# Optimization experiments

Measured on AMD Instinct MI355X. Metric: run time of the kernel, lower is better.

## Reference

```python
"""Two layers of a chunk-causal hybrid streaming-encoder trunk (Hymba-style parallel head groups).

Per layer:
  x = x + W_out [ FoX(xn) || MultiScalePool(xn) ],   xn = RMSNorm(x), one combined input projection
  x = x + MemCrossAttn(RMSNorm(x), RMSNorm(mem))      (4 heads, QK-norm, 256 memory tokens)
  x = x + SwiGLU(RMSNorm(x))
Inputs:  x (BATCH, SEQ, D_MODEL), mem (BATCH, 256, D_MODEL), per-layer parameters stacked on a leading DEPTH axis.
Output:  (BATCH, SEQ, D_MODEL).
"""
import jax, jax.numpy as jnp
from jax import lax

D_MODEL = 1024
BATCH = 8
SEQ = 8192
DEPTH = 2

MEM_LEN = 256
FOX_HEADS = 8
FOX_HEAD_DIM = 64
FOX_WIDTH = FOX_HEADS * FOX_HEAD_DIM
POOL_WIDTH = D_MODEL - FOX_WIDTH
POOL_WINDOWS = (2, 4, 8, 16)
POOL_GROUPS = len(POOL_WINDOWS)
POOL_GROUP_DIM = POOL_WIDTH // POOL_GROUPS
IN_COLS = 3 * FOX_WIDTH + POOL_WIDTH + FOX_HEADS
MEM_HEADS = 4
MEM_HEAD_DIM = 128
MEM_WIDTH = MEM_HEADS * MEM_HEAD_DIM
D_FF = ((-(-8 * D_MODEL // 3) + 255) // 256) * 256
Q_BLOCK = 128
EPS = 1e-6


def rmsnorm(x, g):
    xf = x.astype(jnp.float32)
    y = xf * lax.rsqrt(jnp.mean(xf * xf, axis=-1, keepdims=True) + EPS)
    return (y * g.astype(jnp.float32)).astype(x.dtype)


def forgetting_attention(q, k, v, f_logit):
    """q,k,v: (B,H,S,Dh) (q,k already RMS-normalised); f_logit: (B,H,S).
    logit[t,s] = q_t.k_s/sqrt(Dh) + sum_{s<j<=t} log f_j, s <= t."""
    c = jnp.cumsum(jax.nn.log_sigmoid(f_logit.astype(jnp.float32)), axis=-1)
    scale = FOX_HEAD_DIM ** -0.5
    S = q.shape[2]
    outs = []
    for start in range(0, S, Q_BLOCK):
        end = start + Q_BLOCK
        qb = q[:, :, start:end]
        kb = k[:, :, :end]
        vb = v[:, :, :end]
        s = jnp.einsum('bhqd,bhkd->bhqk', qb, kb, preferred_element_type=jnp.float32) * scale
        s = s + c[:, :, start:end, None] - c[:, :, None, :end]
        qpos = start + jnp.arange(Q_BLOCK)
        kpos = jnp.arange(end)
        s = jnp.where(kpos[None, :] <= qpos[:, None], s, -jnp.inf)
        p = jax.nn.softmax(s, axis=-1)
        outs.append(jnp.einsum('bhqk,bhkd->bhqd', p.astype(vb.dtype), vb))
    return jnp.concatenate(outs, axis=2)


def multiscale_pool(p, w_pool, pool_scale):
    """p: (B,S,POOL_WIDTH). Group g: trailing mean over POOL_WINDOWS[g] frames minus the frame,
    then a per-group linear map and per-channel scale."""
    B, S, _ = p.shape
    pf = p.astype(jnp.float32).reshape(B, S, POOL_GROUPS, POOL_GROUP_DIM)
    cs = jnp.concatenate([jnp.zeros((B, 1, POOL_GROUPS, POOL_GROUP_DIM), jnp.float32),
                          jnp.cumsum(pf, axis=1)], axis=1)
    t = jnp.arange(S)
    outs = []
    for g, w in enumerate(POOL_WINDOWS):
        csg = cs[:, :, g]
        lower = jnp.pad(csg, ((0, 0), (w - 1, 0), (0, 0)))[:, :S]
        cnt = jnp.minimum(t + 1, w).astype(jnp.float32)[None, :, None]
        mixed = (csg[:, 1:] - lower) / cnt - pf[:, :, g]
        outs.append(jnp.einsum('bsc,cd->bsd', mixed, w_pool[g].astype(jnp.float32)))
    y = jnp.concatenate(outs, axis=-1) * pool_scale.astype(jnp.float32)
    return y.astype(p.dtype)


def head_split(t, n_heads, head_dim):
    B, S, _ = t.shape
    return t.reshape(B, S, n_heads, head_dim)


def setup_inputs(seed: int = 0) -> dict:
    key = jax.random.key(seed)
    ks = jax.random.split(key, 24)
    f32 = jnp.float32
    D = D_MODEL

    def nrm(k, shape, fan_in):
        return jax.random.normal(k, shape, f32) * (fan_in ** -0.5)

    def gain(k, shape):
        return 1.0 + 0.05 * jax.random.normal(k, shape, f32)

    return {
        "x": jax.random.normal(ks[0], (BATCH, SEQ, D), f32),
        "mem": jax.random.normal(ks[1], (BATCH, MEM_LEN, D), f32),
        "g_mix": gain(ks[2], (DEPTH, D)),
        "w_in": nrm(ks[3], (DEPTH, D, IN_COLS), D),
        "b_forget": 3.0 + 0.5 * jax.random.normal(ks[4], (DEPTH, FOX_HEADS), f32),
        "g_q_fox": gain(ks[5], (DEPTH, FOX_HEAD_DIM)),
        "g_k_fox": gain(ks[6], (DEPTH, FOX_HEAD_DIM)),
        "w_pool": nrm(ks[7], (DEPTH, POOL_GROUPS, POOL_GROUP_DIM, POOL_GROUP_DIM), POOL_GROUP_DIM),
        "pool_scale": gain(ks[8], (DEPTH, POOL_WIDTH)),
        "w_out": nrm(ks[9], (DEPTH, D, D), D),
        "g_mem_q": gain(ks[10], (DEPTH, D)),
        "g_mem_kv": gain(ks[11], (DEPTH, D)),
        "w_mem_q": nrm(ks[12], (DEPTH, D, MEM_WIDTH), D),
        "w_mem_kv": nrm(ks[13], (DEPTH, D, 2 * MEM_WIDTH), D),
        "g_q_mem": gain(ks[14], (DEPTH, MEM_HEAD_DIM)),
        "g_k_mem": gain(ks[15], (DEPTH, MEM_HEAD_DIM)),
        "w_mem_out": nrm(ks[16], (DEPTH, MEM_WIDTH, D), MEM_WIDTH),
        "g_ffn": gain(ks[17], (DEPTH, D)),
        "w_gate_up": nrm(ks[18], (DEPTH, D, 2 * D_FF), D),
        "w_down": nrm(ks[19], (DEPTH, D_FF, D), D_FF),
    }


def reference(x, mem, g_mix, w_in, b_forget, g_q_fox, g_k_fox, w_pool, pool_scale, w_out,
              g_mem_q, g_mem_kv, w_mem_q, w_mem_kv, g_q_mem, g_k_mem, w_mem_out,
              g_ffn, w_gate_up, w_down):
    B, S, _ = x.shape
    h = x
    for l in range(DEPTH):
        xn = rmsnorm(h, g_mix[l])
        z = jnp.einsum('bsd,dc->bsc', xn, w_in[l])
        q = z[..., :FOX_WIDTH]
        k = z[..., FOX_WIDTH:2 * FOX_WIDTH]
        v = z[..., 2 * FOX_WIDTH:3 * FOX_WIDTH]
        p_in = z[..., 3 * FOX_WIDTH:3 * FOX_WIDTH + POOL_WIDTH]
        f_logit = z[..., 3 * FOX_WIDTH + POOL_WIDTH:] + b_forget[l]
        q = rmsnorm(head_split(q, FOX_HEADS, FOX_HEAD_DIM), g_q_fox[l]).transpose(0, 2, 1, 3)
        k = rmsnorm(head_split(k, FOX_HEADS, FOX_HEAD_DIM), g_k_fox[l]).transpose(0, 2, 1, 3)
        v = head_split(v, FOX_HEADS, FOX_HEAD_DIM).transpose(0, 2, 1, 3)
        fox = forgetting_attention(q, k, v, f_logit.transpose(0, 2, 1))
        fox = fox.transpose(0, 2, 1, 3).reshape(B, S, FOX_WIDTH)
        pool = multiscale_pool(p_in, w_pool[l], pool_scale[l])
        h = h + jnp.einsum('bsc,cd->bsd', jnp.concatenate([fox, pool], axis=-1), w_out[l])

        hn = rmsnorm(h, g_mem_q[l])
        mn = rmsnorm(mem, g_mem_kv[l])
        mq = rmsnorm(head_split(jnp.einsum('bsd,dc->bsc', hn, w_mem_q[l]), MEM_HEADS, MEM_HEAD_DIM), g_q_mem[l])
        mkv = jnp.einsum('bmd,dc->bmc', mn, w_mem_kv[l])
        mk = rmsnorm(head_split(mkv[..., :MEM_WIDTH], MEM_HEADS, MEM_HEAD_DIM), g_k_mem[l])
        mv = head_split(mkv[..., MEM_WIDTH:], MEM_HEADS, MEM_HEAD_DIM)
        sc = jnp.einsum('bshd,bmhd->bhsm', mq, mk, preferred_element_type=jnp.float32) * (MEM_HEAD_DIM ** -0.5)
        pm = jax.nn.softmax(sc, axis=-1).astype(mv.dtype)
        mo = jnp.einsum('bhsm,bmhd->bshd', pm, mv).reshape(B, S, MEM_WIDTH)
        h = h + jnp.einsum('bsc,cd->bsd', mo, w_mem_out[l])

        hn = rmsnorm(h, g_ffn[l])
        gu = jnp.einsum('bsd,df->bsf', hn, w_gate_up[l])
        act = jax.nn.silu(gu[..., :D_FF]) * gu[..., D_FF:]
        h = h + jnp.einsum('bsf,fd->bsd', act, w_down[l])
    return h
```

## Files before the change

### kernel.hip

```cpp
#include <hip/hip_runtime.h>
#include <hip/hip_cooperative_groups.h>
#include <cstdio>
#include <cstdint>
#include <cstddef>
namespace pg8 {
#define PG8_LAS __attribute__((address_space(3)))
typedef unsigned short bf16_t;
typedef short bf16x8 __attribute__((ext_vector_type(8)));
typedef float f32x4 __attribute__((ext_vector_type(4)));
typedef unsigned u32x4 __attribute__((ext_vector_type(4)));
constexpr int BM = 256, BK = 64, HALF = 128, HTB = HALF * BK * 2  , STAGE_BYTES = 8 * HTB, NXCD = 8, WGM = 8;

__host__ __device__ __forceinline__ int lds_byte(int r, int c) { const int st = (r >> 4) * 2 + (c >> 5), rr = r & 15, cc = c & 31, ob = rr * 64 + cc * 2; return st * 1024 + (ob ^ (((ob >> 9) & 1) << 5)); }
__host__ __device__ __forceinline__ void stage_rc(int b, int& R, int& C) { const int st = b / 1024, sb = b % 1024, swz = sb ^ (((sb >> 9) & 1) << 5); R = (st >> 1) * 16 + swz / 64; C = (st & 1) * 32 + (swz % 64) / 2; }
__host__ __device__ __forceinline__ int perm32(int rho) { const int n = rho >> 4, i = rho & 15; return 8 * (i >> 2) + 4 * n + (i & 3); }

struct Unit { int pm, pn; };
struct Gemm { const bf16_t* A; const bf16_t* Bt; int M, N, K; };

struct StaticOrder {
    int nM, nN, nwg, G, c;
    __host__ __device__ void init(int M, int N, int G_, int c_) { nM = M / BM; nN = N / BM; nwg = nM * nN; G = G_; c = c_; }
    __host__ __device__ bool next(int i, Unit& u) const {
        const long L = (long)i * G + c; if (L >= nwg) return false;
        int wgid = (int)L; { const int q = nwg / NXCD, r = nwg % NXCD, xcd = wgid % NXCD, off = wgid / NXCD; wgid = (xcd < r ? xcd * (q + 1) : r * (q + 1) + (xcd - r) * q) + off; }
        const int nig = WGM * nN, gid = wgid / nig, fm = gid * WGM, gsz = (nM - fm) < WGM ? (nM - fm) : WGM;
        u.pm = fm + ((wgid % nig) % gsz); u.pn = (wgid % nig) / gsz; return true;
    }
    __device__ __forceinline__ void a_ready(const Unit&) const {}
    __device__ __forceinline__ void done(const Unit&) const {}
};

__device__ __forceinline__ unsigned cvt_pk_bf16(float lo, float hi) { unsigned r; asm volatile("v_cvt_pk_bf16_f32 %0, %1, %2" : "=v"(r) : "v"(lo), "v"(hi)); return r; }
typedef unsigned u32x2 __attribute__((ext_vector_type(2)));
constexpr float RMS_EPS = 1e-6f;
constexpr float LOG2E = 1.4426950408889634f;
__device__ __forceinline__ void epi_bar() { asm volatile("s_waitcnt lgkmcnt(0)\n\ts_barrier" ::: "memory"); }
__device__ __forceinline__ float sum4(f32x4 a) { return (a[0] + a[1]) + (a[2] + a[3]); }
__device__ __forceinline__ float sumsq4(f32x4 v) { return (v[0] * v[0] + v[1] * v[1]) + (v[2] * v[2] + v[3] * v[3]); }
__device__ __forceinline__ float rstd_row(const float* ssq, int row) {
    const f32x4* p = (const f32x4*)(ssq + (size_t)row * 16);
    const f32x4 a = p[0], b = p[1], c = p[2], d = p[3];
    return __builtin_amdgcn_rsqf(((sum4(a) + sum4(b)) + (sum4(c) + sum4(d))) * (1.0f / 1024.0f) + RMS_EPS);
}
__device__ __forceinline__ void rstd_to_lds(const float* ssq, int row0, PG8_LAS float* RS) {
    const int t = threadIdx.x; if (t < 256) RS[t] = rstd_row(ssq, row0 + t);
}
__device__ __forceinline__ u32x4 pack8(f32x4 a, f32x4 b) { u32x4 w; w.x = cvt_pk_bf16(a[0], a[1]); w.y = cvt_pk_bf16(a[2], a[3]); w.z = cvt_pk_bf16(b[0], b[1]); w.w = cvt_pk_bf16(b[2], b[3]); return w; }
__device__ __forceinline__ float log2sigmoid(float x) { return LOG2E * (fminf(x, 0.f) - log1pf(expf(-fabsf(x)))); }

struct EpiResid {
    static constexpr bool PERM = false, AFTER_DRAIN = false;
    const float* base; float* out; bf16_t* hb; float* ssq;
    __device__ __forceinline__ void operator()(const f32x4 (&acc)[2][2][4][2], const Unit& u, int wr, int wc, int fr, int fq) const {
        const int col0 = u.pn * BM + wc * 32 + 4 * fq;
#pragma unroll
        for (int ai = 0; ai < 2; ++ai)
#pragma unroll
            for (int m = 0; m < 4; ++m) {
                const int row = u.pm * BM + ai * HALF + wr * 64 + m * 16 + fr; const size_t off = (size_t)row * 1024 + col0; float s = 0.f;
#pragma unroll
                for (int bj = 0; bj < 2; ++bj)
#pragma unroll
                    for (int n = 0; n < 2; ++n) {
                        const f32x4 bs = *(const f32x4*)(base + off + bj * HALF + n * 16); const f32x4 o = bs + acc[ai][bj][m][n];
                        *(f32x4*)(out + off + bj * HALF + n * 16) = o; s += sumsq4(o);
                        u32x2 w; w.x = cvt_pk_bf16(o[0], o[1]); w.y = cvt_pk_bf16(o[2], o[3]); *(u32x2*)(hb + off + bj * HALF + n * 16) = w; }
                s += __shfl_xor(s, 16); s += __shfl_xor(s, 32);
                if (fq == 0) ssq[(size_t)row * 16 + u.pn * 4 + wc] = s;
                if (m & 1) asm volatile("" ::: "memory");
            }
    }
};

struct EpiInProj {
    static constexpr bool PERM = true, AFTER_DRAIN = false;
    const float* ssq; bf16_t *Q, *K, *V, *P; float* LF; const float *gq, *gk, *bfg; PG8_LAS float* X; float qscale;
    __device__ __forceinline__ void operator()(const f32x4 (&acc)[2][2][4][2], const Unit& u, int wr, int wc, int fr, int fq) const {
        const int pn = u.pn, rl0 = wr * 64 + fr; PG8_LAS float* RS = X + 2048;
        rstd_to_lds(ssq, u.pm * BM, RS);
        if (pn < 4) {
#pragma unroll
            for (int ai = 0; ai < 2; ++ai)
#pragma unroll
                for (int m = 0; m < 4; ++m)
#pragma unroll
                    for (int bj = 0; bj < 2; ++bj) { float s = sumsq4(acc[ai][bj][m][0]) + sumsq4(acc[ai][bj][m][1]);
                        s += __shfl_xor(s, 16); s += __shfl_xor(s, 32);
                        if (fq == 0) X[(ai * HALF + rl0 + m * 16) * 8 + bj * 4 + wc] = s; }
        }
        epi_bar();
        if (pn < 4) {
            const float* g = (pn < 2) ? gq : gk; const float extra = (pn < 2) ? qscale : 1.0f; bf16_t* O = (pn < 2) ? Q : K;
            const int dcol = (wc & 1) * 32 + 8 * fq; const f32x4 g0 = *(const f32x4*)(g + dcol) * extra, g1 = *(const f32x4*)(g + dcol + 4) * extra;
            const int colb = (pn & 1) * 256 + wc * 32 + 8 * fq;
#pragma unroll
            for (int ai = 0; ai < 2; ++ai)
#pragma unroll
                for (int m = 0; m < 4; ++m) { const int rl = ai * HALF + rl0 + m * 16; bf16_t* rowp = O + (size_t)(u.pm * BM + rl) * 512 + colb; const float rsv = RS[rl];
#pragma unroll
                    for (int bj = 0; bj < 2; ++bj) { const float hs = X[rl * 8 + bj * 4 + (wc & 2)] + X[rl * 8 + bj * 4 + (wc & 2) + 1];
                        const float sc = rsv * __builtin_amdgcn_rsqf(hs * rsv * rsv * (1.0f / 64.0f) + RMS_EPS);
                        *(u32x4*)(rowp + bj * HALF) = pack8(acc[ai][bj][m][0] * sc * g0, acc[ai][bj][m][1] * sc * g1); }
                    asm volatile("" ::: "memory"); }
        } else if (pn < 8) {
            bf16_t* O = (pn < 6) ? V : P; const int colb = (pn & 1) * 256 + wc * 32 + 8 * fq;
#pragma unroll
            for (int ai = 0; ai < 2; ++ai)
#pragma unroll
                for (int m = 0; m < 4; ++m) { bf16_t* rowp = O + (size_t)(u.pm * BM + ai * HALF + rl0 + m * 16) * 512 + colb; const float rsv = RS[ai * HALF + rl0 + m * 16];
#pragma unroll
                    for (int bj = 0; bj < 2; ++bj) *(u32x4*)(rowp + bj * HALF) = pack8(acc[ai][bj][m][0] * rsv, acc[ai][bj][m][1] * rsv);
                    asm volatile("" ::: "memory"); }
        } else {
            if (wc == 0 && fq == 0) {
                const f32x4 b0 = *(const f32x4*)(bfg), b1 = *(const f32x4*)(bfg + 4);
#pragma unroll
                for (int ai = 0; ai < 2; ++ai)
#pragma unroll
                    for (int m = 0; m < 4; ++m) { float* lp = LF + (size_t)(u.pm * BM + ai * HALF + rl0 + m * 16) * 8; const float rsv = RS[ai * HALF + rl0 + m * 16];
                        const f32x4 z0 = acc[ai][0][m][0] * rsv + b0, z1 = acc[ai][0][m][1] * rsv + b1;
                        *(f32x4*)(lp) = (f32x4){log2sigmoid(z0[0]), log2sigmoid(z0[1]), log2sigmoid(z0[2]), log2sigmoid(z0[3])};
                        *(f32x4*)(lp + 4) = (f32x4){log2sigmoid(z1[0]), log2sigmoid(z1[1]), log2sigmoid(z1[2]), log2sigmoid(z1[3])}; }
            }
        }
    }
};

template <int MODE> struct EpiHead128 {
    static constexpr bool PERM = true, AFTER_DRAIN = false;
    const float* ssq; bf16_t* O; bf16_t* O2; const float* g; PG8_LAS float* X; float oscale;
    __device__ __forceinline__ void operator()(const f32x4 (&acc)[2][2][4][2], const Unit& u, int wr, int wc, int fr, int fq) const {
        const int pn = u.pn, rl0 = wr * 64 + fr; PG8_LAS float* RS = X + 2048;
        if (MODE == 0) rstd_to_lds(ssq, u.pm * BM, RS);
        if (MODE == 0 || pn < 2) {
#pragma unroll
            for (int ai = 0; ai < 2; ++ai)
#pragma unroll
                for (int m = 0; m < 4; ++m)
#pragma unroll
                    for (int bj = 0; bj < 2; ++bj) { float s = sumsq4(acc[ai][bj][m][0]) + sumsq4(acc[ai][bj][m][1]);
                        s += __shfl_xor(s, 16); s += __shfl_xor(s, 32);
                        if (fq == 0) X[(ai * HALF + rl0 + m * 16) * 8 + bj * 4 + wc] = s; }
            epi_bar();
            const int d0 = wc * 32 + 8 * fq; const f32x4 g0 = *(const f32x4*)(g + d0) * oscale, g1 = *(const f32x4*)(g + d0 + 4) * oscale;
#pragma unroll
            for (int ai = 0; ai < 2; ++ai)
#pragma unroll
                for (int m = 0; m < 4; ++m) { const int rl = ai * HALF + rl0 + m * 16; const float rsv = (MODE == 0) ? RS[rl] : 1.0f;
#pragma unroll
                    for (int bj = 0; bj < 2; ++bj) { const f32x4 xs = *(const PG8_LAS f32x4*)(X + rl * 8 + bj * 4);
                        const float sc = rsv * __builtin_amdgcn_rsqf(sum4(xs) * rsv * rsv * (1.0f / 128.0f) + RMS_EPS);
                        bf16_t* dst = (MODE == 0) ? O + (size_t)(u.pm * BM + rl) * 512 + pn * 256 + bj * HALF + d0
                                                  : O + ((size_t)(u.pm * 4 + 2 * pn + bj) * 256 + rl) * 128 + d0;
                        *(u32x4*)dst = pack8(acc[ai][bj][m][0] * sc * g0, acc[ai][bj][m][1] * sc * g1); }
                    asm volatile("" ::: "memory"); }
        } else {
            const int d0 = wc * 32 + 8 * fq;
#pragma unroll
            for (int ai = 0; ai < 2; ++ai)
#pragma unroll
                for (int m = 0; m < 4; ++m) { const int rl = ai * HALF + rl0 + m * 16;
#pragma unroll
                    for (int bj = 0; bj < 2; ++bj) { bf16_t* dst = O2 + ((size_t)(u.pm * 4 + 2 * (pn - 2) + bj) * 128 + d0) * 256 + rl;
                        const u32x4 w = pack8(acc[ai][bj][m][0], acc[ai][bj][m][1]);
                        dst[0 * 256] = (bf16_t)(w.x & 0xffffu); dst[1 * 256] = (bf16_t)(w.x >> 16); dst[2 * 256] = (bf16_t)(w.y & 0xffffu); dst[3 * 256] = (bf16_t)(w.y >> 16);
                        dst[4 * 256] = (bf16_t)(w.z & 0xffffu); dst[5 * 256] = (bf16_t)(w.z >> 16); dst[6 * 256] = (bf16_t)(w.w & 0xffffu); dst[7 * 256] = (bf16_t)(w.w >> 16); }
                    asm volatile("" ::: "memory"); }
        }
    }
};

struct EpiSwiglu {
    static constexpr bool PERM = true, AFTER_DRAIN = false;
    const float* ssq; bf16_t* ACT; PG8_LAS float* X;
    __device__ __forceinline__ static f32x4 swi(f32x4 gt, f32x4 up) { f32x4 r;
#pragma unroll
        for (int j = 0; j < 4; ++j) { const float e = __builtin_amdgcn_exp2f(-LOG2E * gt[j]); r[j] = gt[j] * __builtin_amdgcn_rcpf(1.0f + e) * up[j]; }
        return r; }
    __device__ __forceinline__ void operator()(const f32x4 (&acc)[2][2][4][2], const Unit& u, int wr, int wc, int fr, int fq) const {
        const int rl0 = wr * 64 + fr, colb = u.pn * 128 + wc * 32 + 8 * fq; PG8_LAS float* RS = X + 2048;
        rstd_to_lds(ssq, u.pm * BM, RS); epi_bar();
#pragma unroll
        for (int ai = 0; ai < 2; ++ai)
#pragma unroll
            for (int m = 0; m < 4; ++m) { const int row = u.pm * BM + ai * HALF + rl0 + m * 16; const float rs = RS[ai * HALF + rl0 + m * 16];
                const f32x4 a0 = swi(acc[ai][0][m][0] * rs, acc[ai][1][m][0] * rs), a1 = swi(acc[ai][0][m][1] * rs, acc[ai][1][m][1] * rs);
                *(u32x4*)(ACT + (size_t)row * 2816 + colb) = pack8(a0, a1); asm volatile("" ::: "memory"); }
    }
};

struct RangeOrder {
    int nN, c0, n, c;
    __host__ __device__ bool next(int i, Unit& u) const { const int k = c - c0; if (i != 0 || k < 0 || k >= n) return false; u.pm = k / nN; u.pn = k % nN; return true; }
    __device__ __forceinline__ void a_ready(const Unit&) const {}
    __device__ __forceinline__ void done(const Unit&) const {}
};
template <class Epi, class Sched, bool ALIGN_EPI = false, bool SP2 = false>
__device__ __forceinline__ void gemm_phase(PG8_LAS unsigned char* lds, const Gemm g, const Sched& S, const Epi& E) {
    int tid_l = threadIdx.x; asm volatile("" : "+v"(tid_l));
    const int tid = tid_l, wid = __builtin_amdgcn_readfirstlane(tid >> 6), lane = tid & 63, wr = wid >> 2, wc = wid & 3, fr = lane & 15, fq = lane >> 4;
    const int K = g.K, nt = K / BK;
    unsigned voffA[2], voffB[2];
#pragma unroll
    for (int i = 0; i < 2; ++i) { int R, C; stage_rc(tid * 16 + i * 8192, R, C); const int Rb = Epi::PERM ? ((R & ~31) + perm32(R & 31)) : R;
        voffA[i] = (unsigned)(R * K + C) * 2u; voffB[i] = (unsigned)(Rb * K + C) * 2u; }
    const size_t kstep = (size_t)(BK * 2);
    const size_t hstep = (size_t)HALF * K * 2;
    const size_t tstep = 2 * hstep;
    const unsigned ldsw = (unsigned)wid * 1024u;
    const int aoff = lds_byte(wr * 64 + fr, fq * 8), boff = lds_byte(wc * 32 + fr, fq * 8);
#define PG8_SA(b, h) (((b) * 2 + (h)) * HTB)
#define PG8_SB(b, h) ((4 + (b) * 2 + (h)) * HTB)
#define PG8_STAGE(bufoff, gbase, voff) do { _Pragma("unroll") for (int _i = 0; _i < 2; ++_i) \
        __builtin_amdgcn_global_load_lds((const unsigned*)((const char*)(gbase) + (voff)[_i]), (PG8_LAS unsigned*)(lds + (bufoff) + ldsw + _i * 8192), 16, 0, 0); } while (0)
#define PG8_LDA(dst, b, h) do { _Pragma("unroll") for (int m = 0; m < 4; ++m) _Pragma("unroll") for (int k = 0; k < 2; ++k) dst[m][k] = *(const PG8_LAS bf16x8*)(lds + PG8_SA(b, h) + aoff + m * 2048 + k * 1024); } while (0)
#define PG8_LDB(dst, b, h) do { _Pragma("unroll") for (int n = 0; n < 2; ++n) _Pragma("unroll") for (int k = 0; k < 2; ++k) dst[n][k] = *(const PG8_LAS bf16x8*)(lds + PG8_SB(b, h) + boff + n * 2048 + k * 1024); } while (0)
#define PG8_MMA(ai, bj, At, Bt) do { __builtin_amdgcn_s_setprio(1); _Pragma("unroll") for (int m = 0; m < 4; ++m) _Pragma("unroll") for (int n = 0; n < 2; ++n) _Pragma("unroll") for (int k = 0; k < 2; ++k) \
        acc[ai][bj][m][n] = __builtin_amdgcn_mfma_f32_16x16x32_bf16(Bt[n][k], At[m][k], acc[ai][bj][m][n], 0, 0, 0); __builtin_amdgcn_s_setprio(0); } while (0)
#define PG8_WAIT_V(n) asm volatile("s_waitcnt vmcnt(" #n ")" ::: "memory")
#define PG8_WAIT_L(n) asm volatile("s_waitcnt lgkmcnt(" #n ")" ::: "memory")
#define PG8_BAR __builtin_amdgcn_s_barrier()
#define PG8_SCHED __builtin_amdgcn_sched_barrier(0)
// ... 443 lines not shown
__device__ __forceinline__ void tr_item(const float* W, int N, int k0, int n0, const float* g, bf16* WT, int Kdst, int drow0, LAS float* scr, int lane) {
    const int nn = lane & 31; const bool ok = (n0 + nn) < N;
#pragma unroll 8
    for (int i = 0; i < 32; ++i) { const int kk = 2 * i + (lane >> 5); float v = ok ? W[(size_t)(k0 + kk) * N + n0 + nn] : 0.f; if (g) v *= g[k0 + kk]; scr[kk * 33 + nn] = v; }
    asm volatile("s_waitcnt lgkmcnt(0)" ::: "memory");
    const int c = lane & 7;
#pragma unroll
    for (int j = 0; j < 4; ++j) { const int n = (lane >> 3) + 8 * j; const LAS float* s = scr + (8 * c) * 33 + n;
        v4u o; o.x = pk2(s[0 * 33], s[1 * 33]); o.y = pk2(s[2 * 33], s[3 * 33]); o.z = pk2(s[4 * 33], s[5 * 33]); o.w = pk2(s[6 * 33], s[7 * 33]);
        *(v4u*)(WT + (size_t)(drow0 + n) * Kdst + k0 + 8 * c) = o; }
    asm volatile("s_waitcnt lgkmcnt(0)" ::: "memory");
}

#ifndef PHMASK
#define PHMASK 0x3ff
#endif
__device__ __forceinline__ unsigned long long karg(int k) {
    const __attribute__((address_space(4))) unsigned long long* ka = (const __attribute__((address_space(4))) unsigned long long*)__builtin_amdgcn_kernarg_segment_ptr();
    asm volatile("" : "+s"(ka)); return ka[k];
}
#define GSYNC() grid.sync()
struct Args { const float* in[20]; float* out; unsigned char* ws; };

__global__ void __launch_bounds__(NWAVES * 64, 2) fwd_megakernel(Args args) {
    extern __shared__ __attribute__((aligned(16))) unsigned char lds[];
    cg::grid_group grid = cg::this_grid();
    LAS unsigned char* const L = (LAS unsigned char*)lds;
    const int wave = __builtin_amdgcn_readfirstlane((int)threadIdx.x >> 6);
    const int G = gridDim.x, bx = blockIdx.x;
    const int vcu = (G % 8 == 0) ? (bx % 8) * (G / 8) + bx / 8 : bx;
    LAS float* const EX = (LAS float*)(L + EPIX_OFF);
#define DEFPTRS \
    int tid = threadIdx.x; asm volatile("" : "+v"(tid)); const int lane = tid & 63; (void)lane; \
    unsigned char* const ws = (unsigned char*)karg(21); float* const out = (float*)karg(20); (void)out; \
    bf16* const HB = (bf16*)(ws + WS_HB); bf16* const Qb = (bf16*)(ws + WS_Q); bf16* const Kb = (bf16*)(ws + WS_K); bf16* const Vb = (bf16*)(ws + WS_V); bf16* const Pb = (bf16*)(ws + WS_P); \
    bf16* const CAT = (bf16*)(ws + WS_CAT); bf16* const MQ = (bf16*)(ws + WS_MQ); bf16* const MO = (bf16*)(ws + WS_MO); bf16* const ACT = (bf16*)(ws + WS_ACT); \
    float* const LF = (float*)(ws + WS_LF); float* const NC2 = (float*)(ws + WS_NC2); float* const SSQ = (float*)(ws + WS_SSQ); \
    bf16* const MN = (bf16*)(ws + WS_MN); bf16* const MK = (bf16*)(ws + WS_MK); bf16* const MVT = (bf16*)(ws + WS_MVT); \
    (void)HB; (void)Qb; (void)Kb; (void)Vb; (void)Pb; (void)CAT; (void)MQ; (void)MO; (void)ACT; (void)LF; (void)NC2; (void)SSQ; (void)MN; (void)MK; (void)MVT;
#define IN(k) ((const float*)karg(k))

    if constexpr ((PHMASK >> 0) & 1) { DEFPTRS
        LAS float* scr = (LAS float*)(L + wave * 16384);
        const int gw = vcu * NWAVES + wave, NGW = G * NWAVES;
        constexpr int I_IN = 16 * 72, I_OUT = 8 * 32, I_MQ = 16 * 16, I_MKV = 16 * 32, I_MO = 8 * 32, I_GU = 16 * 176, I_D = 44 * 32, I_L = I_IN + I_OUT + I_MQ + I_MKV + I_MO + I_GU + I_D;
        for (int it = gw; it < DEPTH * I_L; it += NGW) {
            const int l = it / I_L; int r = it % I_L; unsigned char* wl = ws + WS_W + (size_t)l * WS_WSTRIDE;
            if (r < I_IN) { const int kb = r / 72, nb = r % 72; tr_item(IN(3) + (size_t)l * DM * NIN, NIN, 64 * kb, 32 * nb, IN(2) + l * DM, (bf16*)(wl + WO_IN), DM, 32 * nb, scr, lane); continue; } r -= I_IN;
            if (r < I_OUT) { const int kb = r / 32, nb = r % 32; tr_item(IN(9) + (size_t)l * DM * DM, DM, 64 * kb, 32 * nb, nullptr, (bf16*)(wl + WO_OUT), DM, 32 * nb, scr, lane); continue; } r -= I_OUT;
            if (r < I_MQ) { const int kb = r / 16, nb = r % 16; tr_item(IN(12) + (size_t)l * DM * 512, 512, 64 * kb, 32 * nb, IN(10) + l * DM, (bf16*)(wl + WO_MQ), DM, 32 * nb, scr, lane); continue; } r -= I_MQ;
            if (r < I_MKV) { const int kb = r / 32, nb = r % 32; tr_item(IN(13) + (size_t)l * DM * 1024, 1024, 64 * kb, 32 * nb, nullptr, (bf16*)(wl + WO_MKV), DM, 32 * nb, scr, lane); continue; } r -= I_MKV;
            if (r < I_MO) { const int kb = r / 32, nb = r % 32; tr_item(IN(16) + (size_t)l * 512 * DM, DM, 64 * kb, 32 * nb, nullptr, (bf16*)(wl + WO_MO), 512, 32 * nb, scr, lane); continue; } r -= I_MO;
            if (r < I_GU) { const int kb = r / 176, nb = r % 176; const int n0 = 32 * nb; const int drow = (n0 < DFF) ? (n0 / 128) * 256 + (n0 % 128) : ((n0 - DFF) / 128) * 256 + 128 + ((n0 - DFF) % 128);
                tr_item(IN(18) + (size_t)l * DM * 2 * DFF, 2 * DFF, 64 * kb, n0, IN(17) + l * DM, (bf16*)(wl + WO_GU), DM, drow, scr, lane); continue; } r -= I_GU;
            { const int kb = r / 32, nb = r % 32; tr_item(IN(19) + (size_t)l * DFF * DM, DM, 64 * kb, 32 * nb, nullptr, (bf16*)(wl + WO_D), DFF, 32 * nb, scr, lane); }
        }
        if (bx == 0 && tid < DEPTH) ((unsigned*)(ws + WS_QCNT))[tid * 64] = 0u;
        for (int idx = bx * 512 + tid; idx < DEPTH * 512 * 1024; idx += G * 512) {
            const int l = idx / (512 * 1024), rem = idx % (512 * 1024), kc = rem / 1024, n = rem % 1024, g = kc >> 7, c = kc & 127;
            const float* wp = IN(7) + ((size_t)(l * 4 + g) * 128 + c) * 128; const float* ps = IN(8) + l * 512 + g * 128; const float* wo = IN(9) + (size_t)l * DM * DM + (size_t)(512 + g * 128) * DM + n;
            float a = 0.f;
            for (int d = 0; d < 128; ++d) a += wp[d] * ps[d] * wo[(size_t)d * DM];
            ((bf16*)(ws + WS_W + (size_t)l * WS_WSTRIDE + WO_OUT))[(size_t)n * DM + 512 + kc] = (bf16)f2bf(a);
        }
        for (int m = gw; m < MTOK; m += NGW) {
            const f32x4* xr = (const f32x4*)(IN(0) + (size_t)m * DM) + lane; f32x4 v[4]; float s = 0.f;
#pragma unroll
            for (int j = 0; j < 4; ++j) { v[j] = xr[64 * j]; s += (v[j].x * v[j].x + v[j].y * v[j].y) + (v[j].z * v[j].z + v[j].w * v[j].w); }
            s = wave_sum(s);
            v2u* o8 = (v2u*)(HB + (size_t)m * DM) + lane;
#pragma unroll
            for (int j = 0; j < 4; ++j) o8[64 * j] = (v2u){pk2(v[j].x, v[j].y), pk2(v[j].z, v[j].w)};
            if (lane < 16) SSQ[(size_t)m * 16 + lane] = (lane == 0) ? s : 0.f;
        }
        for (int m = gw; m < DEPTH * BATCH * MEMLEN; m += NGW) {
            const int l = m / (BATCH * MEMLEN), rr = m % (BATCH * MEMLEN);
            const f32x4* xr = (const f32x4*)(IN(1) + (size_t)rr * DM) + lane; const f32x4* gr = (const f32x4*)(IN(11) + l * DM) + lane; f32x4 v[4]; float s = 0.f;
#pragma unroll
            for (int j = 0; j < 4; ++j) { v[j] = xr[64 * j]; s += (v[j].x * v[j].x + v[j].y * v[j].y) + (v[j].z * v[j].z + v[j].w * v[j].w); }
            const float rstd = 1.0f / sqrtf(wave_sum(s) * (1.0f / DM) + EPS);
            v2u* o8 = (v2u*)(MN + (size_t)m * DM) + lane;
#pragma unroll
            for (int j = 0; j < 4; ++j) { const f32x4 gg = gr[64 * j]; o8[64 * j] = (v2u){pk2(v[j].x * rstd * gg.x, v[j].y * rstd * gg.y), pk2(v[j].z * rstd * gg.z, v[j].w * rstd * gg.w)}; }
        }
    }
    GSYNC();

    for (int l = 0; l < DEPTH; ++l) {
        if constexpr ((PHMASK >> 1) & 1) { DEFPTRS
            pg8::Gemm g{HB, (const bf16*)(ws + WS_W + (size_t)l * WS_WSTRIDE + WO_IN), MTOK, NINP, DM}; pg8::StaticOrder S; S.init(MTOK, NINP, G, bx);
            pg8::EpiInProj E{SSQ, Qb, Kb, Vb, Pb, LF, IN(5) + l * 64, IN(6) + l * 64, IN(4) + l * 8, EX, 0.125f * pg8::LOG2E};
            pg8::gemm_phase<pg8::EpiInProj, pg8::StaticOrder, true, true>(L, g, S, E);
        }
        GSYNC();
        if constexpr ((PHMASK >> 2) & 1) { DEFPTRS
            if (bx < 64) {
                const int b = bx >> 3, h = bx & 7; const float* src = LF + ((size_t)b * SEQ + tid * 16) * 8 + h; float v[16]; float s = 0.f;
#pragma unroll
                for (int j = 0; j < 16; ++j) { s += src[j * 8]; v[j] = s; }
                LAS float* sc = (LAS float*)L; sc[tid] = s; __syncthreads();
                for (int off = 1; off < 512; off <<= 1) { const float t = (tid >= off) ? sc[tid - off] : 0.f; __syncthreads(); sc[tid] += t; __syncthreads(); }
                const float excl = sc[tid] - s; float* dst = NC2 + (size_t)bx * SEQ + tid * 16; LAS float* ncl = (LAS float*)(L + 4096) + tid * 16;
#pragma unroll
                for (int j = 0; j < 16; j += 4) { const f32x4 nv = (f32x4){-(excl + v[j]), -(excl + v[j + 1]), -(excl + v[j + 2]), -(excl + v[j + 3])}; *(f32x4*)(dst + j) = nv; *(LAS f32x4*)(ncl + j) = nv; }
                __syncthreads();
                if (tid < 32) {
                    float gq = 0.f, gk = 0.f; const float* gqp = IN(5) + l * 64; const float* gkp = IN(6) + l * 64;
                    for (int d = 0; d < 64; ++d) { gq = fmaxf(gq, fabsf(gqp[d])); gk = fmaxf(gk, fabsf(gkp[d])); }
                    const float thresh = 2.0f * (64.0f * gq * gk * 0.125f * pg8::LOG2E) + 30.0f;
                    const LAS float* nc = (const LAS float*)(L + 4096); const float ref = nc[256 * tid]; int t = 0;
                    while (t < 4 * tid && ref - nc[64 * t + 63] > thresh) ++t;
                    ((int*)(ws + WS_TS))[bx * 32 + tid] = t & ~1;
                }
                __syncthreads();
            } else if (l == 0 && bx < 128) {
                const int l2 = (bx - 64) >> 5;
                pg8::Gemm g{MN + (size_t)l2 * BATCH * MEMLEN * DM, (const bf16*)(ws + WS_W + (size_t)l2 * WS_WSTRIDE + WO_MKV), BATCH * MEMLEN, 1024, DM};
                pg8::RangeOrder S{4, 64 + 32 * l2, 32, bx};
                pg8::EpiHead128<1> E{nullptr, MK + (size_t)l2 * BATCH * 4 * MEMLEN * 128, MVT + (size_t)l2 * BATCH * 4 * MEMLEN * 128, IN(15) + l2 * 128, EX, 1.0f};
                pg8::gemm_phase<pg8::EpiHead128<1>, pg8::RangeOrder, true, true>(L, g, S, E);
            }
            for (int task = bx * 512 + tid; task < (MTOK / 32) * 64; task += G * 512) {
                const int cgp = task & 63, r0 = (task >> 6) * 32, t0 = r0 & (SEQ - 1), w = 2 << (cgp >> 4);
                const bf16* pp = Pb + (size_t)r0 * 512 + cgp * 8; bf16* op = CAT + (size_t)r0 * DM + 512 + cgp * 8;
                float sum[8];
#pragma unroll
                for (int j = 0; j < 8; ++j) sum[j] = 0.f;
                for (int j = 1; j < w; ++j) if (t0 - j >= 0) { const v4u u = *(const v4u*)(pp - (ptrdiff_t)j * 512);
                    sum[0] += __uint_as_float(u.x << 16); sum[1] += __uint_as_float(u.x & 0xffff0000u); sum[2] += __uint_as_float(u.y << 16); sum[3] += __uint_as_float(u.y & 0xffff0000u);
                    sum[4] += __uint_as_float(u.z << 16); sum[5] += __uint_as_float(u.z & 0xffff0000u); sum[6] += __uint_as_float(u.w << 16); sum[7] += __uint_as_float(u.w & 0xffff0000u); }
                for (int i = 0; i < 32; ++i) {
                    const v4u u = *(const v4u*)(pp + (size_t)i * 512); float cur[8];
                    cur[0] = __uint_as_float(u.x << 16); cur[1] = __uint_as_float(u.x & 0xffff0000u); cur[2] = __uint_as_float(u.y << 16); cur[3] = __uint_as_float(u.y & 0xffff0000u);
                    cur[4] = __uint_as_float(u.z << 16); cur[5] = __uint_as_float(u.z & 0xffff0000u); cur[6] = __uint_as_float(u.w << 16); cur[7] = __uint_as_float(u.w & 0xffff0000u);
                    const int t = t0 + i; const float rc = 1.0f / (float)((t + 1 < w) ? t + 1 : w); float o[8];
#pragma unroll
                    for (int j = 0; j < 8; ++j) { sum[j] += cur[j]; o[j] = sum[j] * rc - cur[j]; }
                    *(v4u*)(op + (size_t)i * DM) = (v4u){pk2(o[0], o[1]), pk2(o[2], o[3]), pk2(o[4], o[5]), pk2(o[6], o[7])};
                    if (t + 1 - w >= 0) { const v4u q = *(const v4u*)(pp + (ptrdiff_t)(i + 1 - w) * 512);
                        sum[0] -= __uint_as_float(q.x << 16); sum[1] -= __uint_as_float(q.x & 0xffff0000u); sum[2] -= __uint_as_float(q.y << 16); sum[3] -= __uint_as_float(q.y & 0xffff0000u);
                        sum[4] -= __uint_as_float(q.z << 16); sum[5] -= __uint_as_float(q.z & 0xffff0000u); sum[6] -= __uint_as_float(q.w << 16); sum[7] -= __uint_as_float(q.w & 0xffff0000u); }
                }
            }
        }
        GSYNC();
        if constexpr ((PHMASK >> 3) & 1) { DEFPTRS
            const attn_body::AttnTensors AT{(const attn_body::bf16*)Qb, (const attn_body::bf16*)Kb, (const attn_body::bf16*)Vb, (attn_body::bf16*)CAT, NC2, (const int*)(ws + WS_TS)};
            const attn_body::QueueOrder S{(unsigned*)(ws + WS_QCNT) + l * 64, (volatile LAS unsigned*)(L + attn_body::ATTN_LDS_BYTES)};
            attn_body::attn_phase<attn_body::QueueOrder, 20>((char*)lds, AT, S);
        }
        GSYNC();
        if constexpr ((PHMASK >> 4) & 1) { DEFPTRS
            pg8::Gemm g{CAT, (const bf16*)(ws + WS_W + (size_t)l * WS_WSTRIDE + WO_OUT), MTOK, DM, DM}; pg8::StaticOrder S; S.init(MTOK, DM, G, bx);
            pg8::EpiResid E{(l == 0) ? IN(0) : out, out, HB, SSQ};
            pg8::gemm_phase<pg8::EpiResid, pg8::StaticOrder, true, true>(L, g, S, E);
        }
        GSYNC();
        if constexpr ((PHMASK >> 5) & 1) { DEFPTRS
            pg8::Gemm g{HB, (const bf16*)(ws + WS_W + (size_t)l * WS_WSTRIDE + WO_MQ), MTOK, 512, DM}; pg8::StaticOrder S; S.init(MTOK, 512, G, bx);
            pg8::EpiHead128<0> E{SSQ, MQ, nullptr, IN(14) + l * 128, EX, 0.08838834764831845f * pg8::LOG2E};
            pg8::gemm_phase<pg8::EpiHead128<0>, pg8::StaticOrder, true, true>(L, g, S, E);
        }
        GSYNC();
        if constexpr ((PHMASK >> 6) & 1) { DEFPTRS
            const int bh = vcu >> 3, b = bh >> 2, h = bh & 3;
            if (bh < BATCH * 4) {
                xat::load_kv(MK + ((size_t)l * BATCH * 4 + bh) * MEMLEN * 128, MVT + ((size_t)l * BATCH * 4 + bh) * MEMLEN * 128, L, tid);
                __syncthreads();
                for (int i = 0; i < 4; ++i) xat::unit(MQ, MO, b, h, (vcu & 7) * 4 + i, L);
                __syncthreads();
            }
        }
        GSYNC();
        if constexpr ((PHMASK >> 7) & 1) { DEFPTRS
            pg8::Gemm g{MO, (const bf16*)(ws + WS_W + (size_t)l * WS_WSTRIDE + WO_MO), MTOK, DM, 512}; pg8::StaticOrder S; S.init(MTOK, DM, G, bx);
            pg8::EpiResid E{out, out, HB, SSQ};
            pg8::gemm_phase<pg8::EpiResid, pg8::StaticOrder, true, true>(L, g, S, E);
        }
        GSYNC();
        if constexpr ((PHMASK >> 8) & 1) { DEFPTRS
            pg8::Gemm g{HB, (const bf16*)(ws + WS_W + (size_t)l * WS_WSTRIDE + WO_GU), MTOK, 2 * DFF, DM}; pg8::StaticOrder S; S.init(MTOK, 2 * DFF, G, bx);
            pg8::EpiSwiglu E{SSQ, ACT, EX};
            pg8::gemm_phase<pg8::EpiSwiglu, pg8::StaticOrder, true, true>(L, g, S, E);
        }
        GSYNC();
        if constexpr ((PHMASK >> 9) & 1) { DEFPTRS
            pg8::Gemm g{ACT, (const bf16*)(ws + WS_W + (size_t)l * WS_WSTRIDE + WO_D), MTOK, DM, DFF}; pg8::StaticOrder S; S.init(MTOK, DM, G, bx);
            pg8::EpiResid E{out, out, HB, SSQ};
            pg8::gemm_phase<pg8::EpiResid, pg8::StaticOrder, true, true>(L, g, S, E);
        }
        if (l + 1 < DEPTH) GSYNC();
    }
}

extern "C" void kernel_launch(void* const* d_in, const int* in_sizes, int n_in, void* d_out, int out_size, void* d_ws, size_t ws_size, hipStream_t stream) {
    static int grid = 0;
    if (grid == 0) {
        if (n_in != 20 || out_size != MTOK * DM || ws_size < WS_END) { fprintf(stderr, "kernel_launch: unexpected shapes (n_in %d, out %d, ws %zu)\n", n_in, out_size, ws_size); grid = -1; return; }
        int dev = 0, cus = 0, per_cu = 0;
        if (hipGetDevice(&dev) != hipSuccess || hipDeviceGetAttribute(&cus, hipDeviceAttributeMultiprocessorCount, dev) != hipSuccess) { grid = -1; return; }
        if (hipFuncSetAttribute((const void*)fwd_megakernel, hipFuncAttributeMaxDynamicSharedMemorySize, LDS_BYTES) != hipSuccess) { fprintf(stderr, "kernel_launch: hipFuncSetAttribute failed\n"); grid = -1; return; }
        if (hipOccupancyMaxActiveBlocksPerMultiprocessor(&per_cu, (const void*)fwd_megakernel, NWAVES * 64, LDS_BYTES) != hipSuccess || per_cu < 1) { fprintf(stderr, "kernel_launch: occupancy query says %d\n", per_cu); per_cu = 1; }
        (void)hipGetLastError();
        grid = cus * 1;
        if (grid != 256) fprintf(stderr, "kernel_launch: %d CUs; the unit orders assume 256\n", grid);
    }
    if (grid < 0) return;
    Args a{};
    for (int i = 0; i < 20; ++i) a.in[i] = (const float*)d_in[i];
    a.out = (float*)d_out; a.ws = (unsigned char*)d_ws;
    void* kargs[] = {&a};
    hipError_t e = hipLaunchCooperativeKernel((const void*)fwd_megakernel, dim3(grid), dim3(NWAVES * 64), kargs, LDS_BYTES, stream);
    if (e != hipSuccess) fprintf(stderr, "kernel_launch: cooperative launch failed: %s (grid %d)\n", hipGetErrorString(e), grid);
}
```

Measured before the change: 5.165 ms.

## Keep residual stream in bf16 workspace instead of fp32 output buffer

The residual epilogues now read the running hidden state from the bf16 copy HB and write it back there, instead of reading and writing an fp32 residual in the output buffer. Only the first layer reads the fp32 input and only the final down-projection writes fp32 output. The epilogue uses the permuted accumulator layout so each lane handles 8 contiguous columns with 16-byte accesses. This removes fp32 residual traffic between phases, but the residual is now accumulated in bf16, which loses precision across the sublayers of both layers.

```diff
diff --git a/kernel.hip b/kernel.hip
--- a/kernel.hip
+++ b/kernel.hip
@@ -50,25 +50,27 @@
 __device__ __forceinline__ float log2sigmoid(float x) { return LOG2E * (fminf(x, 0.f) - log1pf(expf(-fabsf(x)))); }
 
 struct EpiResid {
-    static constexpr bool PERM = false, AFTER_DRAIN = false;
-    const float* base; float* out; bf16_t* hb; float* ssq;
+    static constexpr bool PERM = true, AFTER_DRAIN = false;
+    const float* basef; float* outf; bf16_t* hb; float* ssq;
     __device__ __forceinline__ void operator()(const f32x4 (&acc)[2][2][4][2], const Unit& u, int wr, int wc, int fr, int fq) const {
-        const int col0 = u.pn * BM + wc * 32 + 4 * fq;
+        const int col0 = u.pn * BM + wc * 32 + 8 * fq;
 #pragma unroll
         for (int ai = 0; ai < 2; ++ai)
 #pragma unroll
             for (int m = 0; m < 4; ++m) {
                 const int row = u.pm * BM + ai * HALF + wr * 64 + m * 16 + fr; const size_t off = (size_t)row * 1024 + col0; float s = 0.f;
 #pragma unroll
-                for (int bj = 0; bj < 2; ++bj)
-#pragma unroll
-                    for (int n = 0; n < 2; ++n) {
-                        const f32x4 bs = *(const f32x4*)(base + off + bj * HALF + n * 16); const f32x4 o = bs + acc[ai][bj][m][n];
-                        *(f32x4*)(out + off + bj * HALF + n * 16) = o; s += sumsq4(o);
-                        u32x2 w; w.x = cvt_pk_bf16(o[0], o[1]); w.y = cvt_pk_bf16(o[2], o[3]); *(u32x2*)(hb + off + bj * HALF + n * 16) = w; }
-                s += __shfl_xor(s, 16); s += __shfl_xor(s, 32);
-                if (fq == 0) ssq[(size_t)row * 16 + u.pn * 4 + wc] = s;
-                if (m & 1) asm volatile("" ::: "memory");
+                for (int bj = 0; bj < 2; ++bj) {
+                    f32x4 b0, b1;
+                    if (basef) { b0 = *(const f32x4*)(basef + off + bj * HALF); b1 = *(const f32x4*)(basef + off + bj * HALF + 4); }
+                    else { const u32x4 w = *(const u32x4*)(hb + off + bj * HALF);
+                        b0 = (f32x4){__uint_as_float(w.x << 16), __uint_as_float(w.x & 0xffff0000u), __uint_as_float(w.y << 16), __uint_as_float(w.y & 0xffff0000u)};
+                        b1 = (f32x4){__uint_as_float(w.z << 16), __uint_as_float(w.z & 0xffff0000u), __uint_as_float(w.w << 16), __uint_as_float(w.w & 0xffff0000u)}; }
+                    const f32x4 o0 = b0 + acc[ai][bj][m][0], o1 = b1 + acc[ai][bj][m][1];
+                    if (outf) { *(f32x4*)(outf + off + bj * HALF) = o0; *(f32x4*)(outf + off + bj * HALF + 4) = o1; }
+                    else { *(u32x4*)(hb + off + bj * HALF) = pack8(o0, o1); s += sumsq4(o0) + sumsq4(o1); } }
+                if (!outf) { s += __shfl_xor(s, 16); s += __shfl_xor(s, 32); if (fq == 0) ssq[(size_t)row * 16 + u.pn * 4 + wc] = s; }
+                asm volatile("" ::: "memory");
             }
     }
 };
@@ -818,7 +820,7 @@
         GSYNC();
         if constexpr ((PHMASK >> 4) & 1) { DEFPTRS
             pg8::Gemm g{CAT, (const bf16*)(ws + WS_W + (size_t)l * WS_WSTRIDE + WO_OUT), MTOK, DM, DM}; pg8::StaticOrder S; S.init(MTOK, DM, G, bx);
-            pg8::EpiResid E{(l == 0) ? IN(0) : out, out, HB, SSQ};
+            pg8::EpiResid E{(l == 0) ? IN(0) : nullptr, nullptr, HB, SSQ};
             pg8::gemm_phase<pg8::EpiResid, pg8::StaticOrder, true, true>(L, g, S, E);
         }
         GSYNC();
@@ -840,7 +842,7 @@
         GSYNC();
         if constexpr ((PHMASK >> 7) & 1) { DEFPTRS
             pg8::Gemm g{MO, (const bf16*)(ws + WS_W + (size_t)l * WS_WSTRIDE + WO_MO), MTOK, DM, 512}; pg8::StaticOrder S; S.init(MTOK, DM, G, bx);
-            pg8::EpiResid E{out, out, HB, SSQ};
+            pg8::EpiResid E{nullptr, nullptr, HB, SSQ};
             pg8::gemm_phase<pg8::EpiResid, pg8::StaticOrder, true, true>(L, g, S, E);
         }
         GSYNC();
@@ -852,7 +854,7 @@
         GSYNC();
         if constexpr ((PHMASK >> 9) & 1) { DEFPTRS
             pg8::Gemm g{ACT, (const bf16*)(ws + WS_W + (size_t)l * WS_WSTRIDE + WO_D), MTOK, DM, DFF}; pg8::StaticOrder S; S.init(MTOK, DM, G, bx);
-            pg8::EpiResid E{out, out, HB, SSQ};
+            pg8::EpiResid E{nullptr, (l == DEPTH - 1) ? out : nullptr, HB, SSQ};
             pg8::gemm_phase<pg8::EpiResid, pg8::StaticOrder, true, true>(L, g, S, E);
         }
         if (l + 1 < DEPTH) GSYNC();
```

Measured after the change: 4.667 ms. 1.11x faster.
